# Optimization experiments

Measured on AMD Instinct MI355X. Metric: run time of the kernel, lower is better.

## Reference

```python
import jax, jax.numpy as jnp
from jax import lax

D_MODEL = 1024
BATCH = 2
SEQ = 8192
DEPTH = 2

CTX_LEN = 256
GRID_W = 64
ROPE_THETA = 10000.0
NORM_EPS = 1e-6

RET_HEADS = 4
RET_DK = 32
RET_DV = 64
RET_CHUNK = 128
RET_WIDTH = RET_HEADS * RET_DV
MLA_HEADS = 8
MLA_Q_RANK = 384
MLA_KV_RANK = 256
MLA_NOPE = 64
MLA_ROPE = 32
MLA_DV = 64
MLA_SCALE = (MLA_NOPE + MLA_ROPE) ** -0.5
ATTN_BLOCK = 128
MLA_WIDTH = MLA_HEADS * MLA_DV
POOL_WINDOWS = (2, 4, 8, 16)
POOL_GROUP = 64
POOL_WIDTH = 4 * POOL_GROUP

MIX_WIDTH = RET_WIDTH + MLA_WIDTH + POOL_WIDTH
IN_SECTIONS = (RET_HEADS * RET_DK, RET_HEADS * RET_DK, RET_WIDTH, RET_WIDTH,
               MLA_Q_RANK, MLA_KV_RANK, MLA_ROPE, POOL_WIDTH)
IN_WIDTH = 2 * RET_HEADS * RET_DK + 2 * RET_WIDTH + MLA_Q_RANK + MLA_KV_RANK + MLA_ROPE + POOL_WIDTH

D_FF = 2816
CONV_WIDTH = 3


def rms_norm(x, g):
    xf = x.astype(jnp.float32)
    y = xf * lax.rsqrt(jnp.mean(xf * xf, axis=-1, keepdims=True) + NORM_EPS)
    return (y * g.astype(jnp.float32)).astype(x.dtype)


def modulate(h, shift, scale):
    return h * (1.0 + scale) + shift


def split_in_proj(p):
    offs = []
    acc = 0
    for s in IN_SECTIONS[:-1]:
        acc += s
        offs.append(acc)
    return jnp.split(p, offs, axis=-1)


def split_heads(t, n_heads):
    B, T, _ = t.shape
    return t.reshape(B, T, n_heads, -1).transpose(0, 2, 1, 3)


def merge_heads(t):
    B, H, T, d = t.shape
    return t.transpose(0, 2, 1, 3).reshape(B, T, H * d)


def axial_rope_tables(rows, rot_dim):
    row = jnp.repeat(jnp.arange(rows, dtype=jnp.float32), GRID_W)
    col = jnp.tile(jnp.arange(GRID_W, dtype=jnp.float32), rows)
    n_freq = rot_dim // 4
    inv = ROPE_THETA ** (-jnp.arange(n_freq, dtype=jnp.float32) / n_freq)
    ang = jnp.concatenate([row[:, None] * inv, col[:, None] * inv], axis=-1)
    return jnp.cos(ang), jnp.sin(ang)


def apply_rope(x, cos, sin):
    xf = x.astype(jnp.float32)
    h = xf.shape[-1] // 2
    x1, x2 = xf[..., :h], xf[..., h:]
    return jnp.concatenate([x1 * cos - x2 * sin, x2 * cos + x1 * sin], axis=-1).astype(x.dtype)


def retention_chunkwise(q, k, v, log_g, s0, include_diag):
    B, H, T, _ = q.shape
    dv = v.shape[-1]
    n = T // RET_CHUNK
    idx = jnp.arange(RET_CHUNK, dtype=jnp.float32)
    diff = idx[:, None] - idx[None, :]
    mask = diff >= (0.0 if include_diag else 1.0)
    dmat = jnp.where(mask, jnp.exp(log_g[:, None, None] * jnp.maximum(diff, 0.0)), 0.0)
    q_dec = jnp.exp(log_g[:, None] * (idx + 1.0))[:, :, None]
    k_dec = jnp.exp(log_g[:, None] * (RET_CHUNK - 1.0 - idx))[:, :, None]
    c_dec = jnp.exp(log_g * RET_CHUNK)[:, None, None]

    def chunks(t):
        return jnp.moveaxis(t.reshape(B, H, n, RET_CHUNK, t.shape[-1]), 2, 0)

    def step(s, inp):
        qi, ki, vi = inp
        a = jnp.einsum('bhqd,bhkd->bhqk', qi, ki) * dmat
        o = jnp.einsum('bhqk,bhkv->bhqv', a, vi) + jnp.einsum('bhqd,bhdv->bhqv', qi * q_dec, s)
        s = s * c_dec + jnp.einsum('bhkd,bhkv->bhdv', ki * k_dec, vi)
        return s, o

    _, o = lax.scan(step, s0, (chunks(q), chunks(k), chunks(v)))
    return jnp.moveaxis(o, 0, 2).reshape(B, H, T, dv)


def retention_mixer(lat, ctx, decay_f, decay_b, cos, sin, with_ctx_out):
    log_gf = jax.nn.log_sigmoid(decay_f.astype(jnp.float32))
    log_gb = jax.nn.log_sigmoid(decay_b.astype(jnp.float32))

    def ret_q(q, rotate):
        q = split_heads(q, RET_HEADS).astype(jnp.float32)
        return apply_rope(q, cos, sin) if rotate else q

    def ret_kv(k, v, rotate):
        k = split_heads(k, RET_HEADS).astype(jnp.float32) * (RET_DK ** -0.5)
        if rotate:
            k = apply_rope(k, cos, sin)
        return k, split_heads(v, RET_HEADS).astype(jnp.float32)

    def bidir(q, k, v, s_f, s_b):
        fwd = retention_chunkwise(q, k, v, log_gf, s_f, True)
        bwd = retention_chunkwise(jnp.flip(q, 2), jnp.flip(k, 2), jnp.flip(v, 2), log_gb, s_b, False)
        return fwd + jnp.flip(bwd, 2)

    def finish(o, g):
        o = o * lax.rsqrt(jnp.mean(o * o, axis=-1, keepdims=True) + NORM_EPS)
        return (merge_heads(o) * jax.nn.silu(g.astype(jnp.float32))).astype(g.dtype)

    kc, vc = ret_kv(ctx[1], ctx[2], False)
    tc = kc.shape[2]
    m = jnp.arange(tc, dtype=jnp.float32)
    s_f = jnp.einsum('bhmd,bhme->bhde', kc * jnp.exp(log_gf[:, None] * (tc - 1.0 - m))[:, :, None], vc)
    s_b = jnp.einsum('bhmd,bhme->bhde', kc * jnp.exp(log_gb[:, None] * m)[:, :, None], vc)

    ql = ret_q(lat[0], True)
    kl, vl = ret_kv(lat[1], lat[2], True)
    y_lat = finish(bidir(ql, kl, vl, s_f, s_b), lat[3])
    y_ctx = None
    if with_ctx_out:
        z = jnp.zeros_like(s_f)
        y_ctx = finish(bidir(ret_q(ctx[0], False), kc, vc, z, z), ctx[3])
    return y_lat, y_ctx


def mla_attend(qn, qr, kn, kr, v):
    s = jnp.einsum('bhqd,bhkd->bhqk', qn, kn) + jnp.einsum('bhqr,bkr->bhqk', qr, kr)
    p = jax.nn.softmax(s.astype(jnp.float32) * MLA_SCALE, axis=-1)
    return jnp.einsum('bhqk,bhkd->bhqd', p.astype(v.dtype), v)


def mla_mixer(lat, ctx, q_norm_g, w_uq, kv_norm_g, w_ukv, cos, sin, with_ctx_out):

    def queries(cq, rotate):
        B, T, _ = cq.shape
        q = (rms_norm(cq, q_norm_g) @ w_uq).reshape(B, T, MLA_HEADS, MLA_NOPE + MLA_ROPE).transpose(0, 2, 1, 3)
        qn, qr = q[..., :MLA_NOPE], q[..., MLA_NOPE:]
        return qn, (apply_rope(qr, cos, sin) if rotate else qr)

    def keys_values(ckv, kr, rotate):
        B, T, _ = ckv.shape
        kv = (rms_norm(ckv, kv_norm_g) @ w_ukv).reshape(B, T, MLA_HEADS, MLA_NOPE + MLA_DV).transpose(0, 2, 1, 3)
        kr = apply_rope(kr, cos, sin) if rotate else kr
        return kv[..., :MLA_NOPE], kr, kv[..., MLA_NOPE:]

    kn_c, kr_c, v_c = keys_values(ctx[1], ctx[2], False)
    kn_l, kr_l, v_l = keys_values(lat[1], lat[2], True)
    kn = jnp.concatenate([kn_c, kn_l], axis=2)
    kr = jnp.concatenate([kr_c, kr_l], axis=1)
    v = jnp.concatenate([v_c, v_l], axis=2)

    qn, qr = queries(lat[0], True)
    B, H, T, _ = qn.shape
    nb = T // ATTN_BLOCK

    def blocks(t):
        return jnp.moveaxis(t.reshape(B, H, nb, ATTN_BLOCK, t.shape[-1]), 2, 0)

    o = lax.map(lambda qb: mla_attend(qb[0], qb[1], kn, kr, v), (blocks(qn), blocks(qr)))
    y_lat = merge_heads(jnp.moveaxis(o, 0, 2).reshape(B, H, T, MLA_DV))
    y_ctx = None
    if with_ctx_out:
        qn_c, qr_c = queries(ctx[0], False)
        y_ctx = merge_heads(mla_attend(qn_c, qr_c, kn_c, kr_c, v_c))
    return y_lat, y_ctx


def pool_mixer(x, pool_w, pool_scale):
    B, T, _ = x.shape
    xf = x.astype(jnp.float32)
    cs = jnp.pad(jnp.cumsum(xf, axis=1), ((0, 0), (1, 0), (0, 0)))
    t = jnp.arange(T)
    parts = []
    for gi, w in enumerate(POOL_WINDOWS):
        sl = slice(gi * POOL_GROUP, (gi + 1) * POOL_GROUP)
        lo = jnp.clip(t - w // 2, 0, T)
        hi = jnp.clip(t + w - w // 2, 0, T)
        csg = cs[:, :, sl]
        mean = (csg[:, hi] - csg[:, lo]) / (hi - lo).astype(jnp.float32)[None, :, None]
        parts.append(mean - xf[:, :, sl])
    d = jnp.stack(parts, axis=2)
    y = jnp.einsum('btgc,gcd->btgd', d, pool_w.astype(jnp.float32)).reshape(B, T, POOL_WIDTH)
    return (y * pool_scale.astype(jnp.float32)).astype(x.dtype)


def conv_ffn(h, w_up, conv_w, conv_b, w_down):
    u = h @ w_up
    up = jnp.pad(u, ((0, 0), (1, 1), (0, 0)))
    u = up[:, :-2] * conv_w[0] + up[:, 1:-1] * conv_w[1] + up[:, 2:] * conv_w[2] + conv_b
    a, b = jnp.split(u, 2, axis=-1)
    return (jax.nn.silu(a) * b) @ w_down


def trunk_layer(x, xc, mod, mod_c, norm1_g, w_in, ret_decay_f, ret_decay_b, mla_q_norm_g, w_uq,
                mla_kv_norm_g, w_ukv, pool_w, pool_scale, w_out, norm2_g, w_up, conv_w, conv_b, w_down,
                cos_r, sin_r, cos_m, sin_m, with_ctx_out):
    sh1, sc1, g1, sh2, sc2, g2 = jnp.split(mod, 6, axis=-1)
    sh1c, sc1c, g1c, sh2c, sc2c, g2c = jnp.split(mod_c, 6, axis=-1)
    p = split_in_proj(modulate(rms_norm(x, norm1_g), sh1, sc1) @ w_in)
    pc = split_in_proj(modulate(rms_norm(xc, norm1_g), sh1c, sc1c) @ w_in)

    y_ret, y_ret_c = retention_mixer((p[0], p[1], p[2], p[3]), (pc[0], pc[1], pc[2], pc[3]),
                                     ret_decay_f, ret_decay_b, cos_r, sin_r, with_ctx_out)
    y_mla, y_mla_c = mla_mixer((p[4], p[5], p[6]), (pc[4], pc[5], pc[6]), mla_q_norm_g, w_uq,
                               mla_kv_norm_g, w_ukv, cos_m, sin_m, with_ctx_out)
    y_pool = pool_mixer(p[7], pool_w, pool_scale)

    x = x + g1 * (jnp.concatenate([y_ret, y_mla, y_pool], axis=-1) @ w_out)
    x = x + g2 * conv_ffn(modulate(rms_norm(x, norm2_g), sh2, sc2), w_up, conv_w, conv_b, w_down)
    if with_ctx_out:
        y_pool_c = pool_mixer(pc[7], pool_w, pool_scale)
        xc = xc + g1c * (jnp.concatenate([y_ret_c, y_mla_c, y_pool_c], axis=-1) @ w_out)
        xc = xc + g2c * conv_ffn(modulate(rms_norm(xc, norm2_g), sh2c, sc2c), w_up, conv_w, conv_b, w_down)
    return x, xc


def setup_inputs(seed: int = 0) -> dict:
    key = jax.random.key(seed)
    ks = jax.random.split(key, 24)
    f32 = jnp.float32
    L = DEPTH

    def nrm(k, shape, scale):
        return jax.random.normal(k, shape, f32) * scale

    def gain(k, shape):
        return 1.0 + 0.02 * jax.random.normal(k, shape, f32)

    heads = jnp.arange(RET_HEADS, dtype=f32)
    decay_logit = jnp.log(jnp.exp2(5.0 + heads) - 1.0)
    return {
        'x': nrm(ks[0], (BATCH, SEQ, D_MODEL), 1.0),
        'c': nrm(ks[1], (BATCH, D_MODEL), 1.0),
        'ctx': nrm(ks[2], (BATCH, CTX_LEN, D_MODEL), 1.0),
        'c_ctx': nrm(ks[3], (D_MODEL,), 1.0),
        'w_mod': nrm(ks[4], (L, D_MODEL, 6 * D_MODEL), 0.5 * D_MODEL ** -0.5),
        'b_mod': nrm(ks[5], (L, 6 * D_MODEL), 0.01),
        'norm1_g': gain(ks[6], (L, D_MODEL)),
        'w_in': nrm(ks[7], (L, D_MODEL, IN_WIDTH), D_MODEL ** -0.5),
        'ret_decay_f': decay_logit + nrm(ks[8], (L, RET_HEADS), 0.1),
        'ret_decay_b': decay_logit + nrm(ks[9], (L, RET_HEADS), 0.1),
        'mla_q_norm_g': gain(ks[10], (L, MLA_Q_RANK)),
        'w_uq': nrm(ks[11], (L, MLA_Q_RANK, MLA_HEADS * (MLA_NOPE + MLA_ROPE)), MLA_Q_RANK ** -0.5),
        'mla_kv_norm_g': gain(ks[12], (L, MLA_KV_RANK)),
# ... rest of the reference not shown
```

## Files before the change

### kernel.hip

```cpp
#include <hip/hip_runtime.h>
#include <hip/hip_cooperative_groups.h>
#include <cstdio>
#include <cstdint>
namespace cg = cooperative_groups;

#ifndef MK_MULTI
#define MK_MULTI 0
#endif

namespace pg8 {
#define PG8_LAS __attribute__((address_space(3)))
typedef unsigned short bf16_t;
typedef short bf16x8 __attribute__((ext_vector_type(8)));
typedef float f32x4 __attribute__((ext_vector_type(4)));
typedef unsigned u32x4 __attribute__((ext_vector_type(4)));
constexpr int BM = 256, BK = 64, HALF = 128, HTB = HALF * BK * 2  , STAGE_BYTES = 8 * HTB, NXCD = 8, WGM = 8;

__host__ __device__ __forceinline__ int lds_byte(int r, int c) { const int st = (r >> 4) * 2 + (c >> 5), rr = r & 15, cc = c & 31, ob = rr * 64 + cc * 2; return st * 1024 + (ob ^ (((ob >> 9) & 1) << 5)); }
__host__ __device__ __forceinline__ void stage_rc(int b, int& R, int& C) { const int st = b / 1024, sb = b % 1024, swz = sb ^ (((sb >> 9) & 1) << 5); R = (st >> 1) * 16 + swz / 64; C = (st & 1) * 32 + (swz % 64) / 2; }
__host__ __device__ __forceinline__ int perm32(int rho) { const int n = rho >> 4, i = rho & 15; return 8 * (i >> 2) + 4 * n + (i & 3); }

struct Unit { int pm, pn; };
struct Gemm { const bf16_t* A; const bf16_t* Bt; int M, N, K, lda, ldb; };

// ... 29 lines not shown
    }
};
struct EpiResid {
    static constexpr bool PERM = false, AFTER_DRAIN = false;
    float* X; const float* gate; int row_tile0;
    __device__ __forceinline__ void operator()(const f32x4 (&acc)[2][2][4][2], const Unit& u, int wr, int wc, int fr, int fq) const {
        const int tpm = u.pm + row_tile0; const int bb = tpm / 33, jj = tpm - bb * 33; const float* gv = gate + (jj == 0 ? 2 : bb) * 6144;
        const int col0 = u.pn * BM + wc * 32 + 4 * fq;
#pragma unroll
        for (int ai = 0; ai < 2; ++ai)
#pragma unroll
            for (int m = 0; m < 4; ++m) { float* rowp = X + (size_t)(tpm * BM + ai * HALF + wr * 64 + m * 16 + fr) * 1024 + col0;
#pragma unroll
                for (int bj = 0; bj < 2; ++bj) {
#pragma unroll
                    for (int n = 0; n < 2; ++n) { f32x4* q = (f32x4*)(rowp + bj * HALF + n * 16); const f32x4 gq = *(const f32x4*)(gv + col0 + bj * HALF + n * 16); f32x4 xv = *q; xv = xv + gq * acc[ai][bj][m][n]; *q = xv; }
                    asm volatile("" ::: "memory"); } }
    }
};
struct EpiPart {
    static constexpr bool PERM = false, AFTER_DRAIN = false;
    float* out; int accum;
    __device__ __forceinline__ void operator()(const f32x4 (&acc)[2][2][4][2], const Unit& u, int wr, int wc, int fr, int fq) const {
        const int t = u.pm / 33; const int col0 = u.pn * BM + wc * 32 + 4 * fq;
#pragma unroll
        for (int ai = 0; ai < 2; ++ai)
#pragma unroll
            for (int m = 0; m < 4; ++m) { float* rowp = out + (size_t)(t * BM + ai * HALF + wr * 64 + m * 16 + fr) * 1024 + col0;
#pragma unroll
                for (int bj = 0; bj < 2; ++bj) {
#pragma unroll
                    for (int n = 0; n < 2; ++n) { f32x4* q = (f32x4*)(rowp + bj * HALF + n * 16); f32x4 v = acc[ai][bj][m][n]; if (accum) v = v + *q; *q = v; }
                    asm volatile("" ::: "memory"); } }
    }
};

template <class Epi, class Sched, bool ALIGN_EPI = false, bool SP2 = false>
__device__ __forceinline__ void gemm_phase(PG8_LAS unsigned char* lds, const Gemm g, const Sched& S, const Epi& E) {
    int tid = threadIdx.x; asm volatile("" : "+v"(tid));
    const int wid = __builtin_amdgcn_readfirstlane(tid >> 6), lane = tid & 63, wr = wid >> 2, wc = wid & 3, fr = lane & 15, fq = lane >> 4;
    int K = g.K; asm volatile("" : "+s"(K));
    const int nt = K / BK;
    unsigned voffA[2], voffB[2];
#pragma unroll
    for (int i = 0; i < 2; ++i) { int R, C; stage_rc(tid * 16 + i * 8192, R, C); const int Rb = Epi::PERM ? ((R & ~31) + perm32(R & 31)) : R;
        voffA[i] = (unsigned)(R * g.lda + C) * 2u; voffB[i] = (unsigned)(Rb * g.ldb + C) * 2u; }
    const size_t kstep = (size_t)(BK * 2);
    const size_t hstepA = (size_t)HALF * g.lda * 2, hstepB = (size_t)HALF * g.ldb * 2;
    const size_t tstepA = 2 * hstepA, tstepB = 2 * hstepB;
    const unsigned ldsw = (unsigned)wid * 1024u;
    const int aoff = lds_byte(wr * 64 + fr, fq * 8), boff = lds_byte(wc * 32 + fr, fq * 8);
#define PG8_SA(b, h) (((b) * 2 + (h)) * HTB)
#define PG8_SB(b, h) ((4 + (b) * 2 + (h)) * HTB)
#define PG8_STAGE(bufoff, gbase, voff) do { _Pragma("unroll") for (int _i = 0; _i < 2; ++_i) \
        __builtin_amdgcn_global_load_lds((const unsigned*)((const char*)(gbase) + (voff)[_i]), (PG8_LAS unsigned*)(lds + (bufoff) + ldsw + _i * 8192), 16, 0, 0); } while (0)
#define PG8_LDA(dst, b, h) do { _Pragma("unroll") for (int m = 0; m < 4; ++m) _Pragma("unroll") for (int k = 0; k < 2; ++k) dst[m][k] = *(const PG8_LAS bf16x8*)(lds + PG8_SA(b, h) + aoff + m * 2048 + k * 1024); } while (0)
#define PG8_LDB(dst, b, h) do { _Pragma("unroll") for (int n = 0; n < 2; ++n) _Pragma("unroll") for (int k = 0; k < 2; ++k) dst[n][k] = *(const PG8_LAS bf16x8*)(lds + PG8_SB(b, h) + boff + n * 2048 + k * 1024); } while (0)
#define PG8_MMA(ai, bj, At, Bt) do { __builtin_amdgcn_s_setprio(1); _Pragma("unroll") for (int m = 0; m < 4; ++m) _Pragma("unroll") for (int n = 0; n < 2; ++n) _Pragma("unroll") for (int k = 0; k < 2; ++k) \
        acc[ai][bj][m][n] = __builtin_amdgcn_mfma_f32_16x16x32_bf16(Bt[n][k], At[m][k], acc[ai][bj][m][n], 0, 0, 0); __builtin_amdgcn_s_setprio(0); } while (0)
#define PG8_WAIT_V(n) asm volatile("s_waitcnt vmcnt(" #n ")" ::: "memory")
#define PG8_WAIT_L(n) asm volatile("s_waitcnt lgkmcnt(" #n ")" ::: "memory")
#define PG8_BAR __builtin_amdgcn_s_barrier()
#define PG8_SCHED __builtin_amdgcn_sched_barrier(0)
    Unit cur, nxt; int ui = 0;
    if (!S.next(0, cur)) return;
    f32x4 acc[2][2][4][2];
// ... 76 lines not shown
    if constexpr (!ALIGN_EPI) { if (wr == 0) PG8_BAR; }
    PG8_BAR;
    if constexpr (Epi::AFTER_DRAIN) { E.fused(acc, cur, wr, wc, fr, fq, lds, wid, lane); S.done(cur); }
#undef PG8_SA
#undef PG8_SB
#undef PG8_STAGE
#undef PG8_LDA
#undef PG8_LDB
#undef PG8_MMA
#undef PG8_WAIT_V
#undef PG8_WAIT_L
#undef PG8_BAR
#undef PG8_SCHED
}
}

#define DEV __device__ __forceinline__
#define LAS __attribute__((address_space(3)))
typedef unsigned short bf16_t;
typedef short bf16x8 __attribute__((ext_vector_type(8)));
typedef float f32x4 __attribute__((ext_vector_type(4)));
typedef float f32x2 __attribute__((ext_vector_type(2)));
typedef float f32x16 __attribute__((ext_vector_type(16)));
typedef unsigned u32x4 __attribute__((ext_vector_type(4)));
typedef unsigned u32x2 __attribute__((ext_vector_type(2)));

constexpr int R = 16896, RB = 8448, NCTX = 256, TL = 8192, DM = 1024, INW = 1696, DFF = 2816, HFF = 1408;
constexpr int NWG_T = 512;
constexpr float EPS = 1e-6f;
constexpr int LDS_BYTES = 147456;
constexpr size_t OFF_X = 0, OFF_HN = 69206016, OFF_W = 103809024, OFF_MOD = 152174592, OFF_ROPE = 152436736, OFF_OV = 153485312;
constexpr size_t OV_Q = 0, OV_KN = 25952256, OV_VT = 43253760, OV_SLOC = 60555264, OV_SIN = 69206016, OV_U = 0;
constexpr size_t OFF_PART = 250100224;
constexpr size_t WS_NEED = OFF_PART + 8388608;
constexpr size_t W_IN = 0, W_UQ = 1835008, W_KN = 2129920, W_V = 2260992, W_OUT = 2392064, W_UP = 3440640, W_DN = 9207808, W_LAYER = 12091392;

struct Params {
    const float *x, *c, *ctx, *c_ctx, *w_mod, *b_mod, *norm1_g, *w_in, *ret_decay_f, *ret_decay_b, *mla_q_norm_g, *w_uq, *mla_kv_norm_g, *w_ukv,
        *pool_w, *pool_scale, *w_out, *norm2_g, *w_up, *conv_w, *conv_b, *w_down, *final_norm_g;
    float* out; unsigned char* ws; int ph_lo, ph_hi;
};

DEV int otid() { int t = threadIdx.x; asm volatile("" : "+v"(t)); return t; }
DEV float bf2f(unsigned short x) { return __uint_as_float((unsigned)x << 16); }
DEV unsigned f2bf(float f) { unsigned u = __float_as_uint(f); return (u + 0x7fffu + ((u >> 16) & 1u)) >> 16; }
DEV unsigned pk2(float lo, float hi) { return f2bf(lo) | (f2bf(hi) << 16); }
DEV float wave_sum(float v) {
#pragma unroll
    for (int o = 1; o < 64; o <<= 1) v += __shfl_xor(v, o);
    return v;
}
DEV float siluf(float x) { return x / (1.0f + __expf(-x)); }
DEV int crow(int r, int hi) { return (r & 3) + 8 * (r >> 2) + 4 * hi; }
DEV bf16x8 pack8(float a0, float a1, float a2, float a3, float a4, float a5, float a6, float a7) {
    u32x4 w; w.x = pg8::cvt_pk_bf16(a0, a1); w.y = pg8::cvt_pk_bf16(a2, a3); w.z = pg8::cvt_pk_bf16(a4, a5); w.w = pg8::cvt_pk_bf16(a6, a7);
    return __builtin_bit_cast(bf16x8, w);
}
DEV int row_mi(int r) { const int b = r / RB; const int s = r - b * RB; return s < NCTX ? 2 : b; }

DEV void transpose_item(const float* W, int K, int Nsrc, bf16_t* WT, int n0, int cs, int k0, float* scr, int lane) {
#pragma unroll
    for (int i = 0; i < 32; ++i) { const int kk = 2 * i + (lane >> 5); scr[kk * 33 + (lane & 31)] = cs >= 0 ? W[(size_t)(k0 + kk) * Nsrc + cs + (lane & 31)] : 0.f; }
    asm volatile("s_waitcnt lgkmcnt(0)" ::: "memory");
    const int c = lane & 7;
#pragma unroll
    for (int j = 0; j < 4; ++j) { const int n = (lane >> 3) + 8 * j; const float* s = scr + (8 * c) * 33 + n;
        u32x4 o; o.x = pk2(s[0 * 33], s[1 * 33]); o.y = pk2(s[2 * 33], s[3 * 33]); o.z = pk2(s[4 * 33], s[5 * 33]); o.w = pk2(s[6 * 33], s[7 * 33]);
        *(u32x4*)(WT + (size_t)(n0 + n) * K + k0 + 8 * c) = o; }
    asm volatile("s_waitcnt lgkmcnt(0)" ::: "memory");
}
DEV int map_in(int n0) { return n0 < 1440 ? n0 : (n0 < INW ? -2 : -1); }
DEV int map_kn(int n0) { return (n0 >> 6) * 128 + (n0 & 63); }
DEV int map_v(int n0) { return (n0 >> 6) * 128 + 64 + (n0 & 63); }
DEV int map_up(int n0) { const int hf = n0 / DFF, w = n0 - hf * DFF; return w < HFF ? hf * HFF + w : DFF + hf * HFF + (w - HFF); }

DEV void phase_prep(const Params& p, unsigned char* lds) {
    const int tid = otid(), lane = tid & 63, wid = tid >> 6;
    unsigned char* ws = p.ws;
    { f32x2* rope = (f32x2*)(ws + OFF_ROPE);
      for (int idx = blockIdx.x * NWG_T + tid; idx < TL * 16; idx += gridDim.x * NWG_T) { const int t = idx >> 4, i = idx & 15; const int pos = i < 8 ? (t >> 6) : (t & 63);
          const float inv = exp2f(-(float)(i & 7) * 0.125f * 13.287712379549449f); const float ang = (float)pos * inv; f32x2 cs; cs.x = __cosf(ang); cs.y = __sinf(ang); rope[idx] = cs; } }
    { float* scv = (float*)lds;
      float* red = scv + 3 * 1024;
      for (int i = tid; i < 3 * 1024; i += NWG_T) { const int v = i >> 10, k = i & 1023; const float cv = v < 2 ? p.c[v * 1024 + k] : p.c_ctx[k]; scv[i] = siluf(cv); }
      __syncthreads();
      float* modv = (float*)(ws + OFF_MOD);
      for (int it = blockIdx.x; it < 192; it += gridDim.x) { const int l = it / 96, col0 = (it % 96) * 64;
          const float* wm = p.w_mod + (size_t)l * 1024 * 6144 + col0 + lane; float a0 = 0.f, a1 = 0.f, a2 = 0.f;
#pragma unroll 16
          for (int k = wid * 128; k < wid * 128 + 128; ++k) { const float w = wm[(size_t)k * 6144]; a0 += scv[k] * w; a1 += scv[1024 + k] * w; a2 += scv[2048 + k] * w; }
          red[(wid * 3 + 0) * 64 + lane] = a0; red[(wid * 3 + 1) * 64 + lane] = a1; red[(wid * 3 + 2) * 64 + lane] = a2;
          __syncthreads();
          if (tid < 192) { const int v = tid >> 6, cl = tid & 63; float s = 0.f;
#pragma unroll
              for (int w = 0; w < 8; ++w) s += red[(w * 3 + v) * 64 + cl];
              modv[((size_t)l * 3 + v) * 6144 + col0 + cl] = s + p.b_mod[l * 6144 + col0 + cl]; }
          __syncthreads(); }
    }
    { float* scr = (float*)(lds + 32768 + wid * 8704);
      const int gw = blockIdx.x * 8 + wid, NGW = gridDim.x * 8;
      constexpr int I_IN = 16 * 56, I_UQ = 6 * 24, I_KN = 4 * 16, I_V = 4 * 16, I_OUT = 16 * 32, I_UP = 16 * 176, I_DN = 44 * 32, I_L = I_IN + I_UQ + I_KN + I_V + I_OUT + I_UP + I_DN;
      for (int it = gw; it < 2 * I_L; it += NGW) { const int l = it / I_L; int r = it - l * I_L; bf16_t* wl = (bf16_t*)(ws + OFF_W) + (size_t)l * W_LAYER;
          const float* src; int K, Nsrc, nbn, mp; size_t doff;
          if (r < I_IN) { src = p.w_in + (size_t)l * 1024 * INW; K = 1024; Nsrc = INW; nbn = 56; mp = 1; doff = W_IN; }
          else if ((r -= I_IN) < I_UQ) { src = p.w_uq + (size_t)l * 384 * 768; K = 384; Nsrc = 768; nbn = 24; mp = 0; doff = W_UQ; }
          else if ((r -= I_UQ) < I_KN) { src = p.w_ukv + (size_t)l * 256 * 1024; K = 256; Nsrc = 1024; nbn = 16; mp = 2; doff = W_KN; }
          else if ((r -= I_KN) < I_V) { src = p.w_ukv + (size_t)l * 256 * 1024; K = 256; Nsrc = 1024; nbn = 16; mp = 3; doff = W_V; }
// ... 285 lines not shown
        for (int r = 0; r < 16; ++r) s[r] = 0.f;
        s = __builtin_amdgcn_mfma_f32_32x32x16_bf16(kf0, qf0, s, 0, 0, 0); s = __builtin_amdgcn_mfma_f32_32x32x16_bf16(kf1, qf1, s, 0, 0, 0);
#pragma unroll
        for (int r = 0; r < 16; ++r) { const int m = 32 * kb + crow(r, hi); const int dl = n - m; const float e = dl >= 0 ? lf * (float)dl : lb * (float)(-dl); s[r] *= __builtin_amdgcn_exp2f(e); }
#pragma unroll
        for (int jp = 0; jp < 2; ++jp) { const bf16x8 pb = pack8(s[8 * jp + 0], s[8 * jp + 1], s[8 * jp + 2], s[8 * jp + 3], s[8 * jp + 4], s[8 * jp + 5], s[8 * jp + 6], s[8 * jp + 7]);
            const unsigned char* vp = vbase + (32 * kb + 16 * jp) * 2;
            const u32x2 a00 = *(const u32x2*)vp, a01 = *(const u32x2*)(vp + 16), a10 = *(const u32x2*)(vp + 32 * RT_VP), a11 = *(const u32x2*)(vp + 32 * RT_VP + 16);
            const bf16x8 A0 = __builtin_bit_cast(bf16x8, (u32x4){a00.x, a00.y, a01.x, a01.y}), A1 = __builtin_bit_cast(bf16x8, (u32x4){a10.x, a10.y, a11.x, a11.y});
            o0 = __builtin_amdgcn_mfma_f32_32x32x16_bf16(A0, pb, o0, 0, 0, 0); o1 = __builtin_amdgcn_mfma_f32_32x32x16_bf16(A1, pb, o1, 0, 0, 0); }
    }
    { const float df = __builtin_amdgcn_exp2f(lf * (float)(n + 1)), db = __builtin_amdgcn_exp2f(lb * (float)(128 - n));
      const unsigned char* sbase = (const unsigned char*)STl + (size_t)(hh * 64 + l32) * RT_SP + hi * 16;
#pragma unroll
      for (int ks = 0; ks < 4; ++ks) { const float dd = ks < 2 ? df : db;
          const bf16x8 qb = (ks & 1) ? pack8(qv1[0] * dd, qv1[1] * dd, qv1[2] * dd, qv1[3] * dd, qv1[4] * dd, qv1[5] * dd, qv1[6] * dd, qv1[7] * dd)
                                     : pack8(qv0[0] * dd, qv0[1] * dd, qv0[2] * dd, qv0[3] * dd, qv0[4] * dd, qv0[5] * dd, qv0[6] * dd, qv0[7] * dd);
          const bf16x8 A0 = *(const bf16x8*)(sbase + ks * 32), A1 = *(const bf16x8*)(sbase + 32 * RT_SP + ks * 32);
          o0 = __builtin_amdgcn_mfma_f32_32x32x16_bf16(A0, qb, o0, 0, 0, 0); o1 = __builtin_amdgcn_mfma_f32_32x32x16_bf16(A1, qb, o1, 0, 0, 0); } }
    float ssq = 0.f;
#pragma unroll
    for (int r = 0; r < 16; ++r) ssq += o0[r] * o0[r] + o1[r] * o1[r];
    ssq += __shfl_xor(ssq, 32);
    const float rstd = rsqrtf(ssq * (1.f / 64.f) + EPS);
    const bf16_t* gp = P + (size_t)rq * INW + 512 + h * 64 + 4 * hi; bf16_t* op = MIX + (size_t)rq * 1024 + h * 64 + 4 * hi;
#pragma unroll
    for (int g4 = 0; g4 < 4; ++g4) { const u32x2 ga = *(const u32x2*)(gp + 8 * g4), gb = *(const u32x2*)(gp + 32 + 8 * g4);
        u32x2 w0, w1;
        w0.x = pk2(o0[4 * g4] * rstd * siluf(bf2f(ga.x & 0xffff)), o0[4 * g4 + 1] * rstd * siluf(bf2f(ga.x >> 16))); w0.y = pk2(o0[4 * g4 + 2] * rstd * siluf(bf2f(ga.y & 0xffff)), o0[4 * g4 + 3] * rstd * siluf(bf2f(ga.y >> 16)));
        w1.x = pk2(o1[4 * g4] * rstd * siluf(bf2f(gb.x & 0xffff)), o1[4 * g4 + 1] * rstd * siluf(bf2f(gb.x >> 16))); w1.y = pk2(o1[4 * g4 + 2] * rstd * siluf(bf2f(gb.y & 0xffff)), o1[4 * g4 + 3] * rstd * siluf(bf2f(gb.y >> 16)));
        *(u32x2*)(op + 8 * g4) = w0; *(u32x2*)(op + 32 + 8 * g4) = w1; }
}

DEV void phase_convact(const Params& p, int l, int hf) {
    const bf16_t* U = (const bf16_t*)(p.ws + OFF_OV + OV_U); bf16_t* ACT = (bf16_t*)p.out;
    const float* cw = p.conv_w + (size_t)l * 3 * 5632; const float* cbv = p.conv_b + (size_t)l * 5632;
    const bf16x8 z = {0, 0, 0, 0, 0, 0, 0, 0};
    for (int idx = blockIdx.x * NWG_T + otid(); idx < 176 * 528; idx += gridDim.x * NWG_T) {
        const int rc = idx / 176, j8 = idx - rc * 176; const int r0 = rc * 32; const int b = r0 / RB, s0 = r0 - b * RB;
        if (l == 1 && s0 < NCTX) continue;
        const int ca = hf * HFF + j8 * 8, cbc = DFF + hf * HFF + j8 * 8;
        f32x4 wa[3][2], wb[3][2], ba[2], bb[2];
#pragma unroll
        for (int k = 0; k < 3; ++k)
#pragma unroll
            for (int q = 0; q < 2; ++q) { wa[k][q] = *(const f32x4*)(cw + k * 5632 + ca + 4 * q); wb[k][q] = *(const f32x4*)(cw + k * 5632 + cbc + 4 * q); }
#pragma unroll
        for (int q = 0; q < 2; ++q) { ba[q] = *(const f32x4*)(cbv + ca + 4 * q); bb[q] = *(const f32x4*)(cbv + cbc + 4 * q); }
        const bool first = (s0 == 0) || (s0 == NCTX); const bool lastc = (s0 + 32 == NCTX) || (s0 + 32 == RB);
        const bf16_t* ur = U + (size_t)r0 * DFF + j8 * 8;
        bf16x8 ra[6], rb[6], na[4], nb[4];
        ra[0] = first ? z : *(const bf16x8*)(ur - DFF); rb[0] = first ? z : *(const bf16x8*)(ur - DFF + HFF);
#pragma unroll
        for (int k = 1; k < 6; ++k) { ra[k] = *(const bf16x8*)(ur + (size_t)(k - 1) * DFF); rb[k] = *(const bf16x8*)(ur + (size_t)(k - 1) * DFF + HFF); }
        for (int g = 0; g < 8; ++g) {
#pragma unroll
            for (int k = 0; k < 4; ++k) { const int i = 4 * g + 5 + k;
                const bool ok = i < 32 || (i == 32 && !lastc);
                na[k] = ok ? *(const bf16x8*)(ur + (size_t)i * DFF) : z; nb[k] = ok ? *(const bf16x8*)(ur + (size_t)i * DFF + HFF) : z; }
#pragma unroll
            for (int k = 0; k < 4; ++k) { float o[8];
#pragma unroll
                for (int j = 0; j < 8; ++j) { const int q = j >> 2, e = j & 3;
                    const float ua = bf2f((unsigned short)ra[k][j]) * wa[0][q][e] + bf2f((unsigned short)ra[k + 1][j]) * wa[1][q][e] + bf2f((unsigned short)ra[k + 2][j]) * wa[2][q][e] + ba[q][e];
                    const float ub = bf2f((unsigned short)rb[k][j]) * wb[0][q][e] + bf2f((unsigned short)rb[k + 1][j]) * wb[1][q][e] + bf2f((unsigned short)rb[k + 2][j]) * wb[2][q][e] + bb[q][e];
                    o[j] = siluf(ua) * ub; }
                *(bf16x8*)(ACT + (size_t)(r0 + 4 * g + k) * HFF + j8 * 8) = pack8(o[0], o[1], o[2], o[3], o[4], o[5], o[6], o[7]); }
            ra[0] = ra[4]; rb[0] = rb[4]; ra[1] = ra[5]; rb[1] = rb[5];
#pragma unroll
            for (int k = 0; k < 4; ++k) { ra[2 + k] = na[k]; rb[2 + k] = nb[k]; }
        }
    }
}

#define RLX_AGENT __ATOMIC_RELAXED, __HIP_MEMORY_SCOPE_AGENT
#define XB_TMO      128
#define XB_XCNT(j)  (256  + 64 * (j))
#define XB_XSUB(j)  (1280 + 64 * (j))
#define XB_XGEN(j)  (2304 + 64 * (j))
#define XB_TOP      3328
#define XB_TOPGEN   3392
#define XCD_BAR_WORDS 3456
#define XB_SPIN_CAP (1u << 18)

__device__ __forceinline__ unsigned xb_ld(unsigned* p)              { return __hip_atomic_load(p, __ATOMIC_RELAXED, __HIP_MEMORY_SCOPE_AGENT); }
__device__ __forceinline__ unsigned xb_add(unsigned* p, unsigned v) { return __hip_atomic_fetch_add(p, v, __ATOMIC_RELAXED, __HIP_MEMORY_SCOPE_AGENT); }
__device__ __forceinline__ unsigned xb_xcc_id() { return (unsigned)__builtin_amdgcn_s_getreg((3 << 11) | 20) & 0xFu; }
#define XB_SPIN(cond, bar) do { unsigned _sp = 0; while (cond) { __builtin_amdgcn_s_sleep(1); \
    if ((++_sp & 255u) == 0u) { if (xb_ld(&(bar)[XB_TMO])) break; if (_sp > XB_SPIN_CAP) { atomicAdd(&(bar)[XB_TMO], 1u); break; } } } } while (0)

struct XcdBarrier {
    unsigned* bar; unsigned x;
    volatile LAS unsigned* st;
};

__device__ __forceinline__ XcdBarrier xcd_barrier_post(unsigned* bar, volatile LAS unsigned* st) {
    XcdBarrier b; b.bar = bar; b.x = xb_xcc_id(); b.st = st;
    if (threadIdx.x == 0) (void)xb_add(&bar[XB_XCNT(b.x)], 1u);
    return b;
}
__device__ __forceinline__ void xcd_barrier_complete(unsigned* bar, unsigned x, unsigned& nloc, unsigned& nx) {
    const unsigned G = gridDim.x * gridDim.y * gridDim.z;
    unsigned sum, cnt, mine, sp = 0u;
    for (;;) {
// ... 19 lines not shown
        const unsigned gen = old / nloc;
        if (old + 1u == (gen + 1u) * nloc) {
            __builtin_amdgcn_fence(__ATOMIC_RELEASE, "agent");
            asm volatile("s_waitcnt vmcnt(0)" ::: "memory");
            const unsigned og = xb_add(&bar[XB_TOP], 1u);
            const unsigned tg = og / nx;
            if (og + 1u == (tg + 1u) * nx) xb_add(&bar[XB_TOPGEN], 1u);
            else XB_SPIN(xb_ld(&bar[XB_TOPGEN]) == tg, bar);
            __builtin_amdgcn_fence(__ATOMIC_ACQUIRE, "agent");
            xb_add(&bar[XB_XGEN(b.x)], 1u);
            asm volatile("s_waitcnt vmcnt(0)" ::: "memory");
        } else {
            XB_SPIN(xb_ld(&bar[XB_XGEN(b.x)]) == gen, bar);
            __builtin_amdgcn_fence(__ATOMIC_ACQUIRE, "agent");
            asm volatile("s_waitcnt vmcnt(0)" ::: "memory");
        }
    }
    __syncthreads();
}


constexpr size_t OFF_CTL = 250000128; constexpr int CTL_BYTES = 16384;
#if defined(__HIP_DEVICE_COMPILE__)
#define KP() const __attribute__((address_space(4))) Params* kp_ = (const __attribute__((address_space(4))) Params*)__builtin_amdgcn_kernarg_segment_ptr(); asm volatile("" : "+s"(kp_)); const Params p = *kp_; \
    bf16_t* HN = (bf16_t*)(p.ws + OFF_HN); bf16_t* P = (bf16_t*)p.out; float* X = (float*)(p.ws + OFF_X); (void)HN; (void)P; (void)X
#else
#define KP() const Params p = p_arg; bf16_t* HN = (bf16_t*)(p.ws + OFF_HN); bf16_t* P = (bf16_t*)p.out; float* X = (float*)(p.ws + OFF_X); (void)HN; (void)P; (void)X
#endif
#define WL() const bf16_t* wl = (const bf16_t*)(p.ws + OFF_W) + (size_t)l * W_LAYER; const float* modv = (const float*)(p.ws + OFF_MOD) + (size_t)l * 3 * 6144; (void)wl; (void)modv
#ifndef DUPM
#define DUPM 0
#endif
#define REP(bit) for (int rep_ = 0; rep_ < (((DUPM) >> (bit)) & 1) + 1; ++rep_)
constexpr int PH_PER_LAYER = 12, N_PHASES = 2 + 2 * PH_PER_LAYER;
__global__ void __launch_bounds__(512, 2) mk_fwd(Params p_arg) {
    extern __shared__ __attribute__((aligned(16))) unsigned char lds[];
    cg::grid_group grid = cg::this_grid();
    const int G = gridDim.x, bx = blockIdx.x; const int vcu = (G % 8 == 0) ? (bx % 8) * (G / 8) + bx / 8 : bx;
    LAS unsigned char* ldsl = (LAS unsigned char*)lds;
    const int ph_lo = p_arg.ph_lo, ph_hi = p_arg.ph_hi;
    volatile LAS unsigned* misc = (volatile LAS unsigned*)(ldsl + (LDS_BYTES - 64));
    { const int t0_ = otid(); if (t0_ < 16) misc[t0_] = 0u; }
    __syncthreads();
    if (ph_hi - ph_lo > 1) (void)xcd_barrier_post((unsigned*)(p_arg.ws + OFF_CTL), misc);
    for (int ph = ph_lo; ph < ph_hi; ++ph) {
        if (ph == 0) { KP(); REP(9) { phase_prep(p, lds); __syncthreads(); } }
        else if (ph == N_PHASES - 1) { KP(); phase_final(p);
#if (DUPM >> 10) & 1
            for (int i = 0; i < 20; ++i) grid.sync();
#endif
        }
        else {
            const int l = (ph - 1) / PH_PER_LAYER, sp = (ph - 1) % PH_PER_LAYER;
            if (sp == 0) { KP(); phase_norm(p, l, 0, l == 0, l == 1 ? (const float*)(p.ws + OFF_MOD) + 2 * 6144 + 5120 : nullptr); }
            else if (sp == 1) { KP(); WL(); REP(1) { __syncthreads();
                pg8::Gemm g{HN, wl + W_IN, R, 1792, 1024, 1024, 1024}; pg8::StaticOrder S; S.init(R, 1792, G, bx);
                pg8::EpiStore E{P, INW, INW, 1.0f};
                pg8::gemm_phase<pg8::EpiStore, pg8::StaticOrder, true, true>(ldsl, g, S, E); } }
            else if (sp == 2) { KP(); phase_rowwise(p, l); __syncthreads();
                REP(2) phase_pool(p);
                REP(3) for (int it = bx; it < 528; it += G) states_item(p, l, lds, it); }
            else if (sp == 3) { KP(); WL(); REP(4) { __syncthreads();
                { pg8::Gemm g{P + 768, wl + W_UQ, R, 768, 384, INW, 384}; pg8::StaticOrder S; S.init(R, 768, G, bx);
                  pg8::EpiStore E{(bf16_t*)(p.ws + OFF_OV + OV_Q), 768, 768, 0.14724444f};
                  pg8::gemm_phase<pg8::EpiStore, pg8::StaticOrder, true, true>(ldsl, g, S, E); }
                __syncthreads();
                { pg8::Gemm g{P + 1152, wl + W_KN, R, 512, 256, INW, 256}; pg8::StaticOrder S; S.init(R, 512, G, (bx + 58) % G);
                  pg8::EpiStore E{(bf16_t*)(p.ws + OFF_OV + OV_KN), 512, 512, 1.0f};
                  pg8::gemm_phase<pg8::EpiStore, pg8::StaticOrder, true, true>(ldsl, g, S, E); }
                __syncthreads();
                { pg8::Gemm g{wl + W_V, P + 1152, 512, R, 256, 256, INW}; pg8::StaticOrder S; S.init(512, R, G, (bx + 182) % G);
                  pg8::EpiStore E{(bf16_t*)(p.ws + OFF_OV + OV_VT), R, R, 1.0f};
                  pg8::gemm_phase<pg8::EpiStore, pg8::StaticOrder, true, true>(ldsl, g, S, E); }
                if (bx >= G - 64) scan_threads(p, l, (bx - (G - 64)) * NWG_T + otid()); } }
            else if (sp == 4) { KP();
                REP(5) for (int u = vcu; u < (l == 0 ? 528 : 512); u += G) attn_unit(p, lds, u);
                REP(6) for (int u = G - 1 - bx; u < (l == 0 ? 264 : 256); u += G) retout_unit(p, l, lds, l == 0 ? u : u + 4 * (u >> 7) + 4); }
            else if (sp == 5) { KP(); WL(); __syncthreads();
                { pg8::Gemm g{HN, wl + W_OUT, R, 1024, 1024, 1024, 1024}; pg8::StaticOrder S; S.init(16384, 1024, G, bx, 1);
                  pg8::EpiResid E{X, modv + 2048, 0};
                  pg8::gemm_phase<pg8::EpiResid, pg8::StaticOrder, true, true>(ldsl, g, S, E); }
                if (l == 0 && bx < 32) { __syncthreads(); const int q = bx >> 3;
                  pg8::Gemm g{HN + q * 256, wl + W_OUT + q * 256, 512, 1024, 256, 1024, 1024}; pg8::StaticOrder S; S.init(512, 1024, G, bx & 7, 2);
                  pg8::EpiPart E{(float*)(p.ws + OFF_PART) + (size_t)q * 524288, 0};
                  pg8::gemm_phase<pg8::EpiPart, pg8::StaticOrder, true, true>(ldsl, g, S, E); } }
            else if (sp == 6) { KP(); WL(); phase_norm(p, l, 1, false, l == 0 ? modv + 2 * 6144 + 2048 : nullptr); }
            else if (sp == 7 || sp == 9 || sp == 11) { KP(); WL();
                __syncthreads();
                if (sp >= 9) { const int hf = sp == 9 ? 0 : 1;
                    { pg8::Gemm g{P, wl + W_DN + hf * HFF, R, 1024, HFF, HFF, DFF}; pg8::StaticOrder S; S.init(16384, 1024, G, bx, 1);
                      pg8::EpiResid E{X, modv + 5120, 0};
                      pg8::gemm_phase<pg8::EpiResid, pg8::StaticOrder, true, true>(ldsl, g, S, E); __syncthreads(); }
                    if (l == 0 && bx < 32) { const int q = bx >> 3; const int koff = q * 384, klen = q < 3 ? 384 : 256;
                      pg8::Gemm g{P + koff, wl + W_DN + hf * HFF + koff, 512, 1024, klen, HFF, DFF}; pg8::StaticOrder S; S.init(512, 1024, G, bx & 7, 2);
                      pg8::EpiPart E{(float*)(p.ws + OFF_PART) + (size_t)q * 524288, hf};
                      pg8::gemm_phase<pg8::EpiPart, pg8::StaticOrder, true, true>(ldsl, g, S, E); __syncthreads(); } }
                if (sp <= 9) REP(7) { __syncthreads(); const int hf = sp == 7 ? 0 : 1;
                    pg8::Gemm g{HN, wl + W_UP + (size_t)hf * DFF * 1024, R, DFF, 1024, 1024, 1024}; pg8::StaticOrder S; S.init(l == 1 ? 16384 : R, DFF, G, (bx + (sp == 9 && l == 0 ? 214 : 0)) % G, l == 1 ? 1 : 0);
                    pg8::EpiStore E{(bf16_t*)(p.ws + OFF_OV + OV_U), DFF, DFF, 1.0f};
                    pg8::gemm_phase<pg8::EpiStore, pg8::StaticOrder, true, true>(ldsl, g, S, E); } }
            else if (sp == 8) { KP(); REP(8) phase_convact(p, l, 0); }
            else if (sp == 10) { KP(); REP(8) phase_convact(p, l, 1); }
        }
        if (ph + 1 < ph_hi) {
            if (ph == ph_lo) grid.sync();
            else { KP(); XcdBarrier b; b.bar = (unsigned*)(p.ws + OFF_CTL); b.x = xb_xcc_id(); b.st = misc; xcd_barrier(b); }
        }
    }
}

extern "C" void kernel_launch(void* const* d_in, const int* in_sizes, int n_in, void* d_out, int out_size, void* d_ws, size_t ws_size, hipStream_t stream) {
    static int grid = 0;
    if (grid == 0) {
        if (n_in != 23 || ws_size < WS_NEED) { fprintf(stderr, "kernel_launch: unexpected problem (n_in %d, ws %zu, need %zu)\n", n_in, ws_size, (size_t)WS_NEED); grid = -1; return; }
        int dev = 0, cus = 0, per_cu = 0;
        hipGetDevice(&dev); hipDeviceGetAttribute(&cus, hipDeviceAttributeMultiprocessorCount, dev);
        if (hipFuncSetAttribute((const void*)mk_fwd, hipFuncAttributeMaxDynamicSharedMemorySize, LDS_BYTES) != hipSuccess) { fprintf(stderr, "kernel_launch: hipFuncSetAttribute failed\n"); grid = -1; return; }
        if (hipOccupancyMaxActiveBlocksPerMultiprocessor(&per_cu, (const void*)mk_fwd, 512, LDS_BYTES) != hipSuccess || per_cu < 1) { fprintf(stderr, "kernel_launch: occupancy query says %d\n", per_cu); per_cu = 1; }
        (void)hipGetLastError();
        grid = cus * per_cu; if (grid > 256) grid = 256;
        fprintf(stderr, "kernel_launch: grid %d (cus %d, per_cu %d)\n", grid, cus, per_cu);
    }
    if (grid < 0) return;
    Params p{};
    const float** pp = (const float**)&p;
    for (int i = 0; i < 23; ++i) pp[i] = (const float*)d_in[i];
    p.out = (float*)d_out; p.ws = (unsigned char*)d_ws;
#if MK_MULTI
    for (int ph = 0; ph < N_PHASES; ++ph) { p.ph_lo = ph; p.ph_hi = ph + 1; void* args[] = {&p};
        hipError_t e = hipLaunchCooperativeKernel((void*)mk_fwd, dim3(grid), dim3(512), args, LDS_BYTES, stream);
        if (e != hipSuccess) { fprintf(stderr, "launch %d failed: %s\n", ph, hipGetErrorString(e)); break; } }
#else
    if (hipMemsetAsync((char*)d_ws + OFF_CTL, 0, CTL_BYTES, stream) != hipSuccess) { fprintf(stderr, "kernel_launch: memset of the barrier words failed\n"); return; }
    p.ph_lo = 0; p.ph_hi = N_PHASES; void* args[] = {&p};
    hipError_t e = hipLaunchCooperativeKernel((void*)mk_fwd, dim3(grid), dim3(512), args, LDS_BYTES, stream);
// ... 4 lines not shown
```

Baseline: 2.543 ms.

## Fuse depthwise conv and SwiGLU into up-projection GEMM epilogue with edge fixup

The up-projection weights are re-laid out so each 256-column tile holds matching gate and value channels. The width-3 depthwise convolution and gated activation then run in the GEMM epilogue, using DPP lane shifts and LDS to exchange neighbouring rows. Tile-boundary rows are saved to an edge buffer and finished in a small fixup phase. This replaces two up-GEMM halves, two conv passes and two down-GEMM halves with one full-width up GEMM, one fixup and one down GEMM, cutting phase count, grid barriers and the round trip of the intermediate through memory. The cost is a heavier epilogue, more register pressure and extra workspace.

Measured after the change: 2.402 ms. 1.06x faster.

```diff
diff --git a/kernel.hip b/kernel.hip
--- a/kernel.hip
+++ b/kernel.hip
@@ -85,6 +85,62 @@
 #pragma unroll
                     for (int n = 0; n < 2; ++n) { f32x4* q = (f32x4*)(rowp + bj * HALF + n * 16); f32x4 v = acc[ai][bj][m][n]; if (accum) v = v + *q; *q = v; }
                     asm volatile("" ::: "memory"); } }
+    }
+};
+template <int CTRL> __device__ __forceinline__ float dpp0(float x) { return __builtin_bit_cast(float, __builtin_amdgcn_update_dpp(0, __builtin_bit_cast(int, x), CTRL, 0xf, 0xf, true)); }
+struct EpiFfn {
+    static constexpr bool PERM = false, AFTER_DRAIN = false;
+    bf16_t* ACT; float* EDGE; const float* cw; const float* cb; PG8_LAS float* xl;
+    __device__ __forceinline__ void operator()(const f32x4 (&acc)[2][2][4][2], const Unit& u, int wr, int wc, int fr, int fq) const {
+        PG8_LAS float* FIRST = xl; PG8_LAS float* LAST = xl + 1024;
+        const int cb0 = wc * 32 + 4 * fq;
+#pragma unroll
+        for (int ai = 0; ai < 2; ++ai)
+#pragma unroll
+            for (int bj = 0; bj < 2; ++bj)
+#pragma unroll
+                for (int n = 0; n < 2; ++n) { const int col = bj * HALF + cb0 + n * 16;
+                    if (fr == 0) *(PG8_LAS f32x4*)(FIRST + (2 * ai + wr) * 256 + col) = acc[ai][bj][0][n];
+                    if (fr == 15) *(PG8_LAS f32x4*)(LAST + (2 * ai + wr) * 256 + col) = acc[ai][bj][3][n]; }
+        if (wr == 0 && fr < 2) {
+#pragma unroll
+            for (int bj = 0; bj < 2; ++bj)
+#pragma unroll
+                for (int n = 0; n < 2; ++n) *(f32x4*)(EDGE + ((size_t)(u.pm * 4 + fr) * 22 + u.pn) * 256 + bj * HALF + cb0 + n * 16) = acc[0][bj][0][n]; }
+        if (wr == 1 && fr >= 14) {
+#pragma unroll
+            for (int bj = 0; bj < 2; ++bj)
+#pragma unroll
+                for (int n = 0; n < 2; ++n) *(f32x4*)(EDGE + ((size_t)(u.pm * 4 + 2 + (fr - 14)) * 22 + u.pn) * 256 + bj * HALF + cb0 + n * 16) = acc[1][bj][3][n]; }
+        asm volatile("s_waitcnt lgkmcnt(0)" ::: "memory"); __builtin_amdgcn_s_barrier(); asm volatile("" ::: "memory");
+#pragma unroll
+        for (int n = 0; n < 2; ++n) { const int ch0 = u.pn * HALF + cb0 + n * 16;
+            f32x4 wa[3], wb[3];
+#pragma unroll
+            for (int k = 0; k < 3; ++k) { wa[k] = *(const f32x4*)(cw + k * 5632 + ch0); wb[k] = *(const f32x4*)(cw + k * 5632 + 2816 + ch0); }
+            const f32x4 ba = *(const f32x4*)(cb + ch0), bb = *(const f32x4*)(cb + 2816 + ch0);
+#pragma unroll
+            for (int ai = 0; ai < 2; ++ai) { const int g = 2 * ai + wr;
+                f32x4 bu[2], bd[2];
+#pragma unroll
+                for (int bj = 0; bj < 2; ++bj) { const int col = bj * HALF + cb0 + n * 16; const f32x4 zz = {0.f, 0.f, 0.f, 0.f};
+                    bu[bj] = g > 0 ? *(const PG8_LAS f32x4*)(LAST + (g - 1) * 256 + col) : zz; bd[bj] = g < 3 ? *(const PG8_LAS f32x4*)(FIRST + (g + 1) * 256 + col) : zz; }
+#pragma unroll
+                for (int m = 0; m < 4; ++m) { float o[4];
+#pragma unroll
+                    for (int e = 0; e < 4; ++e) { float up[2], dn[2];
+#pragma unroll
+                        for (int bj = 0; bj < 2; ++bj) { const float cur = acc[ai][bj][m][n][e];
+                            float x = dpp0<0x111>(cur);
+                            if (m > 0) x += dpp0<0x10F>(acc[ai][bj][m - 1][n][e]); else x += (fr == 0 ? bu[bj][e] : 0.f);
+                            float y = dpp0<0x101>(cur);
+                            if (m < 3) y += dpp0<0x11F>(acc[ai][bj][m + 1][n][e]); else y += (fr == 15 ? bd[bj][e] : 0.f);
+                            up[bj] = x; dn[bj] = y; }
+                        const float ua = wa[0][e] * up[0] + wa[1][e] * acc[ai][0][m][n][e] + wa[2][e] * dn[0] + ba[e];
+                        const float ub = wb[0][e] * up[1] + wb[1][e] * acc[ai][1][m][n][e] + wb[2][e] * dn[1] + bb[e];
+                        o[e] = ua / (1.0f + __expf(-ua)) * ub; }
+                    typedef unsigned u32x2 __attribute__((ext_vector_type(2))); u32x2 w; w.x = cvt_pk_bf16(o[0], o[1]); w.y = cvt_pk_bf16(o[2], o[3]);
+                    *(u32x2*)(ACT + (size_t)(u.pm * BM + ai * HALF + wr * 64 + m * 16 + fr) * 2816 + ch0) = w; } } }
     }
 };
 
@@ -227,7 +283,8 @@
 constexpr size_t OFF_X = 0, OFF_HN = 69206016, OFF_W = 103809024, OFF_MOD = 152174592, OFF_ROPE = 152436736, OFF_OV = 153485312;
 constexpr size_t OV_Q = 0, OV_KN = 25952256, OV_VT = 43253760, OV_SLOC = 60555264, OV_SIN = 69206016, OV_U = 0;
 constexpr size_t OFF_PART = 250100224;
-constexpr size_t WS_NEED = OFF_PART + 8388608;
+constexpr size_t OFF_EDGE = 258488832;
+constexpr size_t WS_NEED = OFF_EDGE + 5947392;
 constexpr size_t W_IN = 0, W_UQ = 1835008, W_KN = 2129920, W_V = 2260992, W_OUT = 2392064, W_UP = 3440640, W_DN = 9207808, W_LAYER = 12091392;
 
 struct Params {
@@ -267,7 +324,7 @@
 DEV int map_in(int n0) { return n0 < 1440 ? n0 : (n0 < INW ? -2 : -1); }
 DEV int map_kn(int n0) { return (n0 >> 6) * 128 + (n0 & 63); }
 DEV int map_v(int n0) { return (n0 >> 6) * 128 + 64 + (n0 & 63); }
-DEV int map_up(int n0) { const int hf = n0 / DFF, w = n0 - hf * DFF; return w < HFF ? hf * HFF + w : DFF + hf * HFF + (w - HFF); }
+DEV int map_up(int n0) { const int pn = n0 >> 8, w = n0 & 255; return w < 128 ? 128 * pn + w : DFF + 128 * pn + (w - 128); }
 
 DEV void phase_prep(const Params& p, unsigned char* lds) {
     const int tid = otid(), lane = tid & 63, wid = tid >> 6;
@@ -619,44 +676,25 @@
         *(u32x2*)(op + 8 * g4) = w0; *(u32x2*)(op + 32 + 8 * g4) = w1; }
 }
 
-DEV void phase_convact(const Params& p, int l, int hf) {
-    const bf16_t* U = (const bf16_t*)(p.ws + OFF_OV + OV_U); bf16_t* ACT = (bf16_t*)p.out;
+DEV void phase_ffn_fixup(const Params& p, int l) {
+    const float* EDGE = (const float*)(p.ws + OFF_EDGE); bf16_t* ACT = (bf16_t*)(p.ws + OFF_OV);
     const float* cw = p.conv_w + (size_t)l * 3 * 5632; const float* cbv = p.conv_b + (size_t)l * 5632;
-    const bf16x8 z = {0, 0, 0, 0, 0, 0, 0, 0};
-    for (int idx = blockIdx.x * NWG_T + otid(); idx < 176 * 528; idx += gridDim.x * NWG_T) {
-        const int rc = idx / 176, j8 = idx - rc * 176; const int r0 = rc * 32; const int b = r0 / RB, s0 = r0 - b * RB;
-        if (l == 1 && s0 < NCTX) continue;
-        const int ca = hf * HFF + j8 * 8, cbc = DFF + hf * HFF + j8 * 8;
-        f32x4 wa[3][2], wb[3][2], ba[2], bb[2];
-#pragma unroll
-        for (int k = 0; k < 3; ++k)
-#pragma unroll
-            for (int q = 0; q < 2; ++q) { wa[k][q] = *(const f32x4*)(cw + k * 5632 + ca + 4 * q); wb[k][q] = *(const f32x4*)(cw + k * 5632 + cbc + 4 * q); }
-#pragma unroll
-        for (int q = 0; q < 2; ++q) { ba[q] = *(const f32x4*)(cbv + ca + 4 * q); bb[q] = *(const f32x4*)(cbv + cbc + 4 * q); }
-        const bool first = (s0 == 0) || (s0 == NCTX); const bool lastc = (s0 + 32 == NCTX) || (s0 + 32 == RB);
-        const bf16_t* ur = U + (size_t)r0 * DFF + j8 * 8;
-        bf16x8 ra[6], rb[6], na[4], nb[4];
-        ra[0] = first ? z : *(const bf16x8*)(ur - DFF); rb[0] = first ? z : *(const bf16x8*)(ur - DFF + HFF);
-#pragma unroll
-        for (int k = 1; k < 6; ++k) { ra[k] = *(const bf16x8*)(ur + (size_t)(k - 1) * DFF); rb[k] = *(const bf16x8*)(ur + (size_t)(k - 1) * DFF + HFF); }
-        for (int g = 0; g < 8; ++g) {
-#pragma unroll
-            for (int k = 0; k < 4; ++k) { const int i = 4 * g + 5 + k;
-                const bool ok = i < 32 || (i == 32 && !lastc);
-                na[k] = ok ? *(const bf16x8*)(ur + (size_t)i * DFF) : z; nb[k] = ok ? *(const bf16x8*)(ur + (size_t)i * DFF + HFF) : z; }
-#pragma unroll
-            for (int k = 0; k < 4; ++k) { float o[8];
-#pragma unroll
-                for (int j = 0; j < 8; ++j) { const int q = j >> 2, e = j & 3;
-                    const float ua = bf2f((unsigned short)ra[k][j]) * wa[0][q][e] + bf2f((unsigned short)ra[k + 1][j]) * wa[1][q][e] + bf2f((unsigned short)ra[k + 2][j]) * wa[2][q][e] + ba[q][e];
-                    const float ub = bf2f((unsigned short)rb[k][j]) * wb[0][q][e] + bf2f((unsigned short)rb[k + 1][j]) * wb[1][q][e] + bf2f((unsigned short)rb[k + 2][j]) * wb[2][q][e] + bb[q][e];
-                    o[j] = siluf(ua) * ub; }
-                *(bf16x8*)(ACT + (size_t)(r0 + 4 * g + k) * HFF + j8 * 8) = pack8(o[0], o[1], o[2], o[3], o[4], o[5], o[6], o[7]); }
-            ra[0] = ra[4]; rb[0] = rb[4]; ra[1] = ra[5]; rb[1] = rb[5];
-#pragma unroll
-            for (int k = 0; k < 4; ++k) { ra[2 + k] = na[k]; rb[2 + k] = nb[k]; }
-        }
+    for (int idx = blockIdx.x * NWG_T + otid(); idx < 66 * 2 * 704; idx += gridDim.x * NWG_T) {
+        const int ch4 = idx % 704, rest = idx / 704; const int which = rest & 1, pm = rest >> 1; const int jj = pm % 33;
+        if (l == 1 && jj == 0) continue;
+        const int ch = 4 * ch4, pn = ch >> 7, c = ch & 127;
+        const bool sstart = jj <= 1, send = (jj == 0) || (jj == 32);
+        const f32x4 zz = {0.f, 0.f, 0.f, 0.f};
+#define EDG(tile, k, half) (*(const f32x4*)(EDGE + ((size_t)((tile) * 4 + (k)) * 22 + pn) * 256 + (half) * 128 + c))
+        f32x4 ua, ub, ca, cb2, da, db;
+        if (which == 0) { ua = sstart ? zz : EDG(pm - 1, 3, 0); ub = sstart ? zz : EDG(pm - 1, 3, 1); ca = EDG(pm, 0, 0); cb2 = EDG(pm, 0, 1); da = EDG(pm, 1, 0); db = EDG(pm, 1, 1); }
+        else { ua = EDG(pm, 2, 0); ub = EDG(pm, 2, 1); ca = EDG(pm, 3, 0); cb2 = EDG(pm, 3, 1); da = send ? zz : EDG(pm + 1, 0, 0); db = send ? zz : EDG(pm + 1, 0, 1); }
+#undef EDG
+        const f32x4 wa0 = *(const f32x4*)(cw + ch), wa1 = *(const f32x4*)(cw + 5632 + ch), wa2 = *(const f32x4*)(cw + 2 * 5632 + ch), ba = *(const f32x4*)(cbv + ch);
+        const f32x4 wb0 = *(const f32x4*)(cw + DFF + ch), wb1 = *(const f32x4*)(cw + 5632 + DFF + ch), wb2 = *(const f32x4*)(cw + 2 * 5632 + DFF + ch), bb = *(const f32x4*)(cbv + DFF + ch);
+        const f32x4 xa = wa0 * ua + wa1 * ca + wa2 * da + ba, xb = wb0 * ub + wb1 * cb2 + wb2 * db + bb;
+        u32x2 w; w.x = pk2(siluf(xa.x) * xb.x, siluf(xa.y) * xb.y); w.y = pk2(siluf(xa.z) * xb.z, siluf(xa.w) * xb.w);
+        *(u32x2*)(ACT + (size_t)(pm * 256 + (which ? 255 : 0)) * DFF + ch) = w;
     }
 }
 
@@ -742,7 +780,7 @@
 #define DUPM 0
 #endif
 #define REP(bit) for (int rep_ = 0; rep_ < (((DUPM) >> (bit)) & 1) + 1; ++rep_)
-constexpr int PH_PER_LAYER = 12, N_PHASES = 2 + 2 * PH_PER_LAYER;
+constexpr int PH_PER_LAYER = 10, N_PHASES = 2 + 2 * PH_PER_LAYER;
 __global__ void __launch_bounds__(512, 2) mk_fwd(Params p_arg) {
     extern __shared__ __attribute__((aligned(16))) unsigned char lds[];
     cg::grid_group grid = cg::this_grid();
@@ -795,22 +833,19 @@
                   pg8::EpiPart E{(float*)(p.ws + OFF_PART) + (size_t)q * 524288, 0};
                   pg8::gemm_phase<pg8::EpiPart, pg8::StaticOrder, true, true>(ldsl, g, S, E); } }
             else if (sp == 6) { KP(); WL(); phase_norm(p, l, 1, false, l == 0 ? modv + 2 * 6144 + 2048 : nullptr); }
-            else if (sp == 7 || sp == 9 || sp == 11) { KP(); WL();
-                __syncthreads();
-                if (sp >= 9) { const int hf = sp == 9 ? 0 : 1;
-                    { pg8::Gemm g{P, wl + W_DN + hf * HFF, R, 1024, HFF, HFF, DFF}; pg8::StaticOrder S; S.init(16384, 1024, G, bx, 1);
-                      pg8::EpiResid E{X, modv + 5120, 0};
-                      pg8::gemm_phase<pg8::EpiResid, pg8::StaticOrder, true, true>(ldsl, g, S, E); __syncthreads(); }
-                    if (l == 0 && bx < 32) { const int q = bx >> 3; const int koff = q * 384, klen = q < 3 ? 384 : 256;
-                      pg8::Gemm g{P + koff, wl + W_DN + hf * HFF + koff, 512, 1024, klen, HFF, DFF}; pg8::StaticOrder S; S.init(512, 1024, G, bx & 7, 2);
-                      pg8::EpiPart E{(float*)(p.ws + OFF_PART) + (size_t)q * 524288, hf};
-                      pg8::gemm_phase<pg8::EpiPart, pg8::StaticOrder, true, true>(ldsl, g, S, E); __syncthreads(); } }
-                if (sp <= 9) REP(7) { __syncthreads(); const int hf = sp == 7 ? 0 : 1;
-                    pg8::Gemm g{HN, wl + W_UP + (size_t)hf * DFF * 1024, R, DFF, 1024, 1024, 1024}; pg8::StaticOrder S; S.init(l == 1 ? 16384 : R, DFF, G, (bx + (sp == 9 && l == 0 ? 214 : 0)) % G, l == 1 ? 1 : 0);
-                    pg8::EpiStore E{(bf16_t*)(p.ws + OFF_OV + OV_U), DFF, DFF, 1.0f};
-                    pg8::gemm_phase<pg8::EpiStore, pg8::StaticOrder, true, true>(ldsl, g, S, E); } }
-            else if (sp == 8) { KP(); REP(8) phase_convact(p, l, 0); }
-            else if (sp == 10) { KP(); REP(8) phase_convact(p, l, 1); }
+            else if (sp == 7) { KP(); WL(); REP(7) { __syncthreads();
+                pg8::Gemm g{HN, wl + W_UP, R, 2 * DFF, 1024, 1024, 1024}; pg8::StaticOrder S; S.init(l == 1 ? 16384 : R, 2 * DFF, G, bx, l == 1 ? 1 : 0);
+                pg8::EpiFfn E{(bf16_t*)(p.ws + OFF_OV), (float*)(p.ws + OFF_EDGE), p.conv_w + (size_t)l * 3 * 5632, p.conv_b + (size_t)l * 5632, (LAS float*)(ldsl + 131072)};
+                pg8::gemm_phase<pg8::EpiFfn, pg8::StaticOrder, true, true>(ldsl, g, S, E); } }
+            else if (sp == 8) { KP(); REP(8) phase_ffn_fixup(p, l); }
+            else if (sp == 9) { KP(); WL(); __syncthreads();
+                { pg8::Gemm g{(const bf16_t*)(p.ws + OFF_OV), wl + W_DN, R, 1024, DFF, DFF, DFF}; pg8::StaticOrder S; S.init(16384, 1024, G, bx, 1);
+                  pg8::EpiResid E{X, modv + 5120, 0};
+                  pg8::gemm_phase<pg8::EpiResid, pg8::StaticOrder, true, true>(ldsl, g, S, E); }
+                if (l == 0 && bx < 32) { __syncthreads(); const int q = bx >> 3; const int koff = q < 2 ? q * 768 : 1536 + (q - 2) * 640, klen = q < 2 ? 768 : 640;
+                  pg8::Gemm g{(const bf16_t*)(p.ws + OFF_OV) + koff, wl + W_DN + koff, 512, 1024, klen, DFF, DFF}; pg8::StaticOrder S; S.init(512, 1024, G, bx & 7, 2);
+                  pg8::EpiPart E{(float*)(p.ws + OFF_PART) + (size_t)q * 524288, 0};
+                  pg8::gemm_phase<pg8::EpiPart, pg8::StaticOrder, true, true>(ldsl, g, S, E); } }
         }
         if (ph + 1 < ph_hi) {
             if (ph == ph_lo) grid.sync();
```
